# Performance work log

Measured on AMD Instinct MI355X. Metric: run time of the kernel, lower is better.

## Reference

```python
import jax
import jax.numpy as jnp
from jax import lax

D_MODEL = 1024
BATCH = 8
SEQ = 4096
DEPTH = 2

CTX_LEN = 256
GRID_W = 64
N_MOD = 6
RMS_EPS = 1e-6
NEG_INF = -1e30
D_POOL = D_MODEL // 2
POOL_WINDOWS = (2, 4, 8, 16)
D_POOL_GROUP = D_POOL // len(POOL_WINDOWS)
NA_HEAD_DIM = 64
D_NA = D_MODEL - D_POOL
NA_HEADS = D_NA // NA_HEAD_DIM
WIN_R = 8
WIN_C = 16
D_IN_EVEN = D_POOL + 3 * D_NA
RW_HEAD = 64
RW_HEADS = D_MODEL // RW_HEAD
DECAY_LORA = 64
AAA_LORA = 64
GATE_LORA = 128
GN_EPS = 64e-5
D_FF = 4 * D_MODEL


def rms_norm(x, g):
    xf = x.astype(jnp.float32)
    y = xf * lax.rsqrt(jnp.mean(xf * xf, axis=-1, keepdims=True) + RMS_EPS)
    return (y * g.astype(jnp.float32)).astype(x.dtype)


def modulate(h, shift, scale):
    return h * (1 + scale) + shift


def squared_relu_mlp(h, w1, w2):
    return jnp.square(jax.nn.relu(h @ w1)) @ w2


def split_heads(t, n_heads, head_dim):
    return t.reshape(t.shape[0], t.shape[1], n_heads, head_dim)


def pool_mixer(u, pool_w, pool_scale):
    L = u.shape[1]
    uf = u.astype(jnp.float32)
    cs = jnp.concatenate([jnp.zeros_like(uf[:, :1]), jnp.cumsum(uf, axis=1)], axis=1)
    t = jnp.arange(L)
    outs = []
    for gi, w in enumerate(POOL_WINDOWS):
        lo = jnp.clip(t - w // 2, 0, L)
        hi = jnp.clip(t + w // 2, 0, L)
        sl = slice(gi * D_POOL_GROUP, (gi + 1) * D_POOL_GROUP)
        csg = cs[..., sl]
        mean = (jnp.take(csg, hi, axis=1) - jnp.take(csg, lo, axis=1)) / (hi - lo).astype(jnp.float32)[None, :, None]
        outs.append((mean - uf[..., sl]).astype(u.dtype) @ pool_w[gi])
    return jnp.concatenate(outs, axis=-1) * pool_scale


def context_attention(q, k, v):
    B, L = q.shape[:2]
    s = jnp.einsum('bqhd,bkhd->bhqk', q, k).astype(jnp.float32) * (NA_HEAD_DIM ** -0.5)
    p = jax.nn.softmax(s, axis=-1).astype(v.dtype)
    return jnp.einsum('bhqk,bkhd->bqhd', p, v).reshape(B, L, D_NA)


def neighbourhood_attention(q, k, v, k_ctx, v_ctx, rpb):
    B, L = q.shape[:2]
    rows = L // GRID_W
    kr = min(WIN_R, rows)
    scale = NA_HEAD_DIM ** -0.5
    grid = lambda t: t.reshape(B, rows, GRID_W, NA_HEADS, NA_HEAD_DIM)
    qg, kg, vg = grid(q), grid(k), grid(v)
    col = jnp.arange(GRID_W)
    c_start = jnp.clip(col - WIN_C // 2, 0, GRID_W - WIN_C)
    col_ok = (col[None, :] >= c_start[:, None]) & (col[None, :] < c_start[:, None] + WIN_C)
    dc_idx = jnp.clip(col[None, :] - col[:, None], -(WIN_C - 1), WIN_C - 1) + WIN_C - 1
    rpb_c = rpb.astype(jnp.float32)[:, :, dc_idx]

    def row_block(args):
        q_row, r = args
        start = jnp.clip(r - kr // 2, 0, rows - kr)
        k_band = lax.dynamic_slice_in_dim(kg, start, kr, axis=1)
        v_band = lax.dynamic_slice_in_dim(vg, start, kr, axis=1)
        s_lat = jnp.einsum('bqhd,brkhd->bhqrk', q_row, k_band).astype(jnp.float32) * scale
        dr_idx = start + jnp.arange(kr) - r + WIN_R - 1
        bias = jnp.take(rpb_c, dr_idx, axis=1).transpose(0, 2, 1, 3)
        s_lat = jnp.where(col_ok[:, None, :], s_lat + bias, NEG_INF)
        s_ctx = jnp.einsum('bqhd,bchd->bhqc', q_row, k_ctx).astype(jnp.float32) * scale
        s = jnp.concatenate([s_lat.reshape(B, NA_HEADS, GRID_W, kr * GRID_W), s_ctx], axis=-1)
        p = jax.nn.softmax(s, axis=-1).astype(v.dtype)
        p_lat = p[..., :kr * GRID_W].reshape(B, NA_HEADS, GRID_W, kr, GRID_W)
        p_ctx = p[..., kr * GRID_W:]
        return (jnp.einsum('bhqrk,brkhd->bqhd', p_lat, v_band)
                + jnp.einsum('bhqc,bchd->bqhd', p_ctx, v_ctx))

    out = lax.map(row_block, (jnp.moveaxis(qg, 1, 0), jnp.arange(rows)))
    return jnp.moveaxis(out, 0, 1).reshape(B, L, D_NA)


def even_mixer(h, hc, w_in, w_out, pool_w, pool_scale, rpb, with_ctx):
    heads = lambda t: split_heads(t, NA_HEADS, NA_HEAD_DIM)
    u = h @ w_in
    q = heads(u[..., D_POOL:D_POOL + D_NA])
    k = heads(u[..., D_POOL + D_NA:D_POOL + 2 * D_NA])
    v = heads(u[..., D_POOL + 2 * D_NA:])
    if with_ctx:
        uc = hc @ w_in
        kv_c = uc[..., D_POOL + D_NA:]
    else:
        kv_c = hc @ w_in[:, D_POOL + D_NA:]
    k_c, v_c = heads(kv_c[..., :D_NA]), heads(kv_c[..., D_NA:])
    y = jnp.concatenate([pool_mixer(u[..., :D_POOL], pool_w, pool_scale),
                         neighbourhood_attention(q, k, v, k_c, v_c, rpb)], axis=-1) @ w_out
    if with_ctx:
        yc = jnp.concatenate([pool_mixer(uc[..., :D_POOL], pool_w, pool_scale),
                              context_attention(heads(uc[..., D_POOL:D_POOL + D_NA]), k_c, v_c)], axis=-1) @ w_out
    else:
        yc = None
    return y, yc


def centred_shift(x):
    prev = jnp.pad(x[:, :-1], ((0, 0), (1, 0), (0, 0)))
    nxt = jnp.pad(x[:, 1:], ((0, 0), (0, 1), (0, 0)))
    return 0.5 * (prev + nxt) - x


def rwkv_features(h, mu, wr, wk, wv, w0, w1, w2, a0, a1, a2, g1, g2, k_k, k_a, with_rg):
    B, L, _ = h.shape
    heads = lambda t: split_heads(t, RW_HEADS, RW_HEAD).astype(jnp.float32)
    xx = centred_shift(h)
    mix = lambda j: h + xx * mu[j]
    xw, xk, xv, xa = mix(1), mix(2), mix(3), mix(4)
    k = xk @ wk
    v = heads(xv @ wv)
    kk = heads(k * k_k)
    kk = kk * lax.rsqrt(jnp.maximum(jnp.sum(kk * kk, axis=-1, keepdims=True), 1e-24))
    kh = heads(k)
    k_a_h = k_a.reshape(RW_HEADS, RW_HEAD).astype(jnp.float32)
    dirs = []
    for d in range(2):
        w_raw = heads(w0[d] + jnp.tanh(xw @ w1[d]) @ w2[d])
        decay = jnp.exp(-jnp.exp(-jax.nn.softplus(-w_raw) - 0.5))
        a = jax.nn.sigmoid(heads(a0[d] + (xa @ a1[d]) @ a2[d]))
        k_d = kh * (1 + (a - 1) * k_a_h)
        dirs.append((decay, k_d, a))
    if with_rg:
        r = heads(mix(0) @ wr)
        g = jax.nn.sigmoid(mix(5) @ g1) @ g2
    else:
        r, g = None, None
    return v, kk, dirs, r, g


def wkv_scan(s0, decay, k, v, kk, a, r, reverse):
    tm = lambda t: jnp.moveaxis(t.astype(jnp.float32), 1, 0)
    emit = r is not None
    xs = (tm(decay), tm(k), tm(v), tm(kk), tm(kk * a)) + ((tm(r),) if emit else ())

    def step(S, inp):
        w_t, k_t, v_t, kk_t, kka_t = inp[:5]
        S = (S * w_t[:, :, None, :]
             - jnp.einsum('bhij,bhj->bhi', S, kk_t)[..., None] * kka_t[:, :, None, :]
             + v_t[..., None] * k_t[:, :, None, :])
        y = jnp.einsum('bhij,bhj->bhi', S, inp[5]) if emit else None
        return S, y

    S, ys = lax.scan(step, s0, xs, reverse=reverse)
    return S, (jnp.moveaxis(ys, 0, 1) if emit else None)


def rwkv_readout(y, r, k_sum, v, g, r_k, ln_g, ln_b, wo, dtype):
    B, L = y.shape[:2]
    mean = jnp.mean(y, axis=-1, keepdims=True)
    var = jnp.mean(jnp.square(y - mean), axis=-1, keepdims=True)
    yn = ((y - mean) * lax.rsqrt(var + GN_EPS)).reshape(B, L, D_MODEL) * ln_g + ln_b
    bonus = (jnp.sum(r * k_sum * r_k.astype(jnp.float32), axis=-1, keepdims=True) * v).reshape(B, L, D_MODEL)
    return ((yn + bonus) * g).astype(dtype) @ wo


def odd_mixer(h, hc, mu, wr, wk, wv, wo, w0, w1, w2, a0, a1, a2, g1, g2, k_k, k_a, r_k, ln_g, ln_b, with_ctx):
    feat = lambda t, rg: rwkv_features(t, mu, wr, wk, wv, w0, w1, w2, a0, a1, a2, g1, g2, k_k, k_a, rg)
    v, kk, dirs, r, g = feat(h, True)
    v_c, kk_c, dirs_c, r_c, g_c = feat(hc, with_ctx)
    s0 = jnp.zeros((h.shape[0], RW_HEADS, RW_HEAD, RW_HEAD), jnp.float32)
    ys, ys_c = [], []
    for d, reverse in enumerate((False, True)):
        decay_c, k_dc, a_c = dirs_c[d]
        s_ctx, y_c = wkv_scan(s0, decay_c, k_dc, v_c, kk_c, a_c, r_c, reverse)
        decay, k_d, a = dirs[d]
        _, y_d = wkv_scan(s_ctx, decay, k_d, v, kk, a, r, reverse)
        ys.append(y_d)
        ys_c.append(y_c)
    y = rwkv_readout(ys[0] + ys[1], r, dirs[0][1] + dirs[1][1], v, g, r_k, ln_g, ln_b, wo, h.dtype)
    if with_ctx:
        yc = rwkv_readout(ys_c[0] + ys_c[1], r_c, dirs_c[0][1] + dirs_c[1][1], v_c, g_c, r_k, ln_g, ln_b, wo, hc.dtype)
    else:
        yc = None
    return y, yc


def setup_inputs(seed: int = 0) -> dict:
    key = jax.random.key(seed)
    ks = iter(jax.random.split(key, 40))
    n_even = (DEPTH + 1) // 2
    n_odd = DEPTH // 2
    D = D_MODEL
    nrm = lambda shape, s: jax.random.normal(next(ks), shape, jnp.float32) * s
    return {
        "x": nrm((BATCH, SEQ, D), 1.0),
        "c": nrm((BATCH, D), 1.0),
        "ctx": nrm((BATCH, CTX_LEN, D), 1.0),
        "c_ctx": nrm((D,), 1.0),
        "ada_w": nrm((DEPTH, D, N_MOD * D), 0.5 * D ** -0.5),
        "ada_b": nrm((DEPTH, N_MOD * D), 0.02),
        "norm_g": 1.0 + nrm((DEPTH, 4, D), 0.1),
        "mlp_w1": nrm((DEPTH, D, D_FF), D ** -0.5),
        "mlp_w2": nrm((DEPTH, D_FF, D), D_FF ** -0.5),
        "ev_w_in": nrm((n_even, D, D_IN_EVEN), D ** -0.5),
        "ev_w_out": nrm((n_even, D, D), D ** -0.5),
        "ev_pool_w": nrm((n_even, len(POOL_WINDOWS), D_POOL_GROUP, D_POOL_GROUP), D_POOL_GROUP ** -0.5),
        "ev_pool_scale": 1.0 + nrm((n_even, D_POOL), 0.1),
        "ev_rpb": nrm((n_even, NA_HEADS, 2 * WIN_R - 1, 2 * WIN_C - 1), 0.1),
        "rw_mu": jax.random.uniform(next(ks), (n_odd, 6, D), jnp.float32),
        "rw_wr": nrm((n_odd, D, D), D ** -0.5),
        "rw_wk": nrm((n_odd, D, D), D ** -0.5),
        "rw_wv": nrm((n_odd, D, D), D ** -0.5),
        "rw_wo": nrm((n_odd, D, D), D ** -0.5),
        "rw_w0": -2.0 + nrm((n_odd, 2, D), 0.5),
        "rw_w1": nrm((n_odd, 2, D, DECAY_LORA), D ** -0.5),
        "rw_w2": nrm((n_odd, 2, DECAY_LORA, D), 0.1 * DECAY_LORA ** -0.5),
        "rw_a0": nrm((n_odd, 2, D), 0.1),
        "rw_a1": nrm((n_odd, 2, D, AAA_LORA), D ** -0.5),
        "rw_a2": nrm((n_odd, 2, AAA_LORA, D), 0.1 * AAA_LORA ** -0.5),
        "rw_g1": nrm((n_odd, D, GATE_LORA), D ** -0.5),
        "rw_g2": nrm((n_odd, GATE_LORA, D), GATE_LORA ** -0.5),
        "rw_kk": 0.85 + nrm((n_odd, D), 0.05),
        "rw_ka": 1.0 + nrm((n_odd, D), 0.05),
        "rw_rk": nrm((n_odd, RW_HEADS, RW_HEAD), 0.1),
        "rw_lng": 1.0 + nrm((n_odd, D), 0.1),
        "rw_lnb": nrm((n_odd, D), 0.01),
    }


def reference(x, c, ctx, c_ctx, ada_w, ada_b, norm_g, mlp_w1, mlp_w2,
              ev_w_in, ev_w_out, ev_pool_w, ev_pool_scale, ev_rpb,
              rw_mu, rw_wr, rw_wk, rw_wv, rw_wo, rw_w0, rw_w1, rw_w2,
              rw_a0, rw_a1, rw_a2, rw_g1, rw_g2, rw_kk, rw_ka, rw_rk, rw_lng, rw_lnb):
# ... rest of the reference not shown
```

## Files before the change

### kernel.hip

```cpp
#include <hip/hip_runtime.h>
#include <hip/hip_cooperative_groups.h>
#include <cstdio>
namespace cg = cooperative_groups;

typedef _Float16 half_t;
typedef _Float16 h8 __attribute__((ext_vector_type(8)));
typedef _Float16 h4 __attribute__((ext_vector_type(4)));
typedef _Float16 h2 __attribute__((ext_vector_type(2)));
typedef float f4 __attribute__((ext_vector_type(4)));

#define RL 32768
#define RC 2048
#define RT 34816
#define MIB (1ull << 20)
#define OFF_WIN (0 * MIB)
#define OFF_WOUT (4 * MIB)
#define OFF_M1 (7 * MIB)
#define OFF_M2 (23 * MIB)
#define OFF_WR (39 * MIB)
#define OFF_WK (41 * MIB)
#define OFF_WV (43 * MIB)
#define OFF_WO (45 * MIB)
#define OFF_L1 (47 * MIB)
#define OFF_W2 (48 * MIB)
#define OFF_A2 (48 * MIB + 256 * 1024)
#define OFF_G2 (48 * MIB + 512 * 1024)
#define OFF_MOD (49 * MIB)
#define OFF_BN (50 * MIB)
#define OFF_XC (54 * MIB)
#define OFF_A0 (62 * MIB)
#define OFF_A1 (130 * MIB)
#define OFF_BIG (198 * MIB)
#define OFF_U OFF_BIG
#define OFF_Z (334 * MIB)
#define OFF_F OFF_BIG
#define OFF_RR OFF_BIG
#define OFF_KK (266 * MIB)
#define OFF_VV (334 * MIB)
#define OFF_L (402 * MIB)
#define OFF_G OFF_BIG
#define OFF_Z1 (266 * MIB)

#define SMEM_BYTES 151552

struct P {
  const float *x, *c, *ctx, *c_ctx, *ada_w, *ada_b, *norm_g, *mlp_w1, *mlp_w2, *ev_w_in, *ev_w_out, *ev_pool_w,
      *ev_pool_scale, *ev_rpb, *rw_mu, *rw_wr, *rw_wk, *rw_wv, *rw_wo, *rw_w0, *rw_w1, *rw_w2, *rw_a0, *rw_a1, *rw_a2,
      *rw_g1, *rw_g2, *rw_kk, *rw_ka, *rw_rk, *rw_lng, *rw_lnb;
  float* out;
  char* ws;
};

__device__ __forceinline__ int tidx() { int v = threadIdx.x; asm volatile("" : "+v"(v)); return v; }
__device__ __forceinline__ int bidx() { int v = blockIdx.x; asm volatile("" : "+s"(v)); return v; }
__device__ __forceinline__ size_t opaque_zero() { size_t z = 0; asm volatile("" : "+s"(z)); return z; }
__device__ __forceinline__ float opaque_f(float v) { asm volatile("" : "+v"(v)); return v; }
__device__ __forceinline__ float sigm(float x) { return 1.f / (1.f + __expf(-x)); }
__device__ __forceinline__ float bperm(float v, int srclane) {
  return __builtin_bit_cast(float, __builtin_amdgcn_ds_bpermute(srclane << 2, __builtin_bit_cast(int, v)));
}
template <int CTRL>
__device__ __forceinline__ float dpp(float x) {
  return __builtin_bit_cast(float, __builtin_amdgcn_mov_dpp(__builtin_bit_cast(int, x), CTRL, 0xf, 0xf, true));
}
__device__ __forceinline__ float red4(float x) { x += dpp<0xB1>(x); x += dpp<0x4E>(x); return x; }
__device__ __forceinline__ float red8(float x) { x = red4(x); x += dpp<0x141>(x); return x; }
__device__ __forceinline__ float red16(float x) { x = red8(x); x += dpp<0x140>(x); return x; }
__device__ __forceinline__ float wave_sum(float v, int lane) {
  v = red16(v);
  v += bperm(v, lane ^ 16);
  v += bperm(v, lane ^ 32);
  return v;
}

struct GemmTile {
  const half_t* A; const half_t* A2; const float* mu; int lda;
  const half_t* Bt; int ldb; int K;
  half_t* C; int ldc; int epi;
  int row0, col0;
  const P* pp;
};

template <bool MIX>
__device__ __forceinline__ void gemm_tile(const GemmTile& g, char* smem) {
  half_t* As = (half_t*)smem;
  half_t* Bs = (half_t*)(smem + 73728);
  const int tid = tidx(), lane = tid & 63, w = tid >> 6;
  const int wm = w >> 1, wn = w & 1, lr = lane & 15, lq = lane >> 4;
  const int ldr = tid >> 3, ldk = (tid & 7) * 8;
  f4 acc[4][4];
#pragma unroll
  for (int i = 0; i < 4; ++i)
#pragma unroll
    for (int j = 0; j < 4; ++j) acc[i][j] = (f4){0.f, 0.f, 0.f, 0.f};
  uint4 ra0, ra1, ra2, ra3, rb0, rb1;
  uint4 rx0, rx1, rx2, rx3;
  float4 mu0, mu1;
  const int nk = g.K >> 6;
  const half_t* Ap = g.A + (size_t)ldr * g.lda + ldk;
  const half_t* A2p = MIX ? g.A2 + (size_t)ldr * g.lda + ldk : nullptr;
  const float* mup = MIX ? g.mu + ldk : nullptr;
  const half_t* Bp = g.Bt + (size_t)ldr * g.ldb + ldk;
  const size_t astep = (size_t)64 * g.lda, bstep = (size_t)64 * g.ldb;
  half_t* asw = As + ldr * 72 + ldk;
  half_t* bsw = Bs + ldr * 72 + ldk;
  const half_t* asr = As + (wm * 64 + lr) * 72 + lq * 8;
  const half_t* bsr = Bs + (wn * 64 + lr) * 72 + lq * 8;

#define GLOAD(kt)                                              \
  {                                                            \
    const int k0 = (kt) * 64;                                  \
    ra0 = *(const uint4*)(Ap + k0);                            \
    ra1 = *(const uint4*)(Ap + astep + k0);                    \
    ra2 = *(const uint4*)(Ap + 2 * astep + k0);                \
    ra3 = *(const uint4*)(Ap + 3 * astep + k0);                \
    rb0 = *(const uint4*)(Bp + k0);                            \
    rb1 = *(const uint4*)(Bp + bstep + k0);                    \
    if (MIX) {                                                 \
      rx0 = *(const uint4*)(A2p + k0);                         \
      rx1 = *(const uint4*)(A2p + astep + k0);                 \
      rx2 = *(const uint4*)(A2p + 2 * astep + k0);             \
      rx3 = *(const uint4*)(A2p + 3 * astep + k0);             \
      mu0 = *(const float4*)(mup + k0);                        \
      mu1 = *(const float4*)(mup + k0 + 4);                    \
    }                                                          \
  }
#define MIXV(r, x) __builtin_bit_cast(uint4, (h8)(__builtin_bit_cast(h8, r) + __builtin_bit_cast(h8, x) * m))
#define SSTORE(buf)                                            \
  {                                                            \
    half_t* as = asw + (buf) * (256 * 72);                     \
    half_t* bs = bsw + (buf) * (128 * 72);                     \
    if (MIX) {                                                 \
      h8 m;                                                    \
      m[0] = (half_t)mu0.x; m[1] = (half_t)mu0.y; m[2] = (half_t)mu0.z; m[3] = (half_t)mu0.w; \
      m[4] = (half_t)mu1.x; m[5] = (half_t)mu1.y; m[6] = (half_t)mu1.z; m[7] = (half_t)mu1.w; \
      ra0 = MIXV(ra0, rx0); ra1 = MIXV(ra1, rx1); ra2 = MIXV(ra2, rx2); ra3 = MIXV(ra3, rx3); \
    }                                                          \
    *(uint4*)(as) = ra0;                                       \
    *(uint4*)(as + 64 * 72) = ra1;                             \
    *(uint4*)(as + 128 * 72) = ra2;                            \
    *(uint4*)(as + 192 * 72) = ra3;                            \
    *(uint4*)(bs) = rb0;                                       \
    *(uint4*)(bs + 64 * 72) = rb1;                             \
  }

  GLOAD(0);
  SSTORE(0);
  __syncthreads();
  for (int kt = 0; kt < nk; ++kt) {
    const bool more = kt + 1 < nk;
    if (more) GLOAD(kt + 1);
    __builtin_amdgcn_sched_barrier(0);
    {
      const half_t* as = asr + (kt & 1) * (256 * 72);
      const half_t* bs = bsr + (kt & 1) * (128 * 72);
#pragma unroll
      for (int ks = 0; ks < 2; ++ks) {
        h8 a[4], b[4];
#pragma unroll
        for (int i = 0; i < 4; ++i) {
          a[i] = *(const h8*)(as + i * 16 * 72 + ks * 32);
          b[i] = *(const h8*)(bs + i * 16 * 72 + ks * 32);
        }
#pragma unroll
        for (int mt = 0; mt < 4; ++mt)
#pragma unroll
          for (int nt = 0; nt < 4; ++nt)
            acc[mt][nt] = __builtin_amdgcn_mfma_f32_16x16x32_f16(b[nt], a[mt], acc[mt][nt], 0, 0, 0);
      }
    }
    if (more) SSTORE((kt + 1) & 1);
    __syncthreads();
  }
#undef GLOAD
#undef SSTORE
#undef MIXV
#pragma unroll
  for (int mt = 0; mt < 4; ++mt) {
    half_t* cp = g.C + (size_t)(wm * 64 + mt * 16 + lr) * g.ldc + wn * 64 + lq * 4;
#pragma unroll
    for (int nt = 0; nt < 4; ++nt) {
      h4 o;
#pragma unroll
      for (int j = 0; j < 4; ++j) {
        float v = acc[mt][nt][j];
        if (g.epi == 1) { v = fmaxf(v, 0.f); v = v * v; }
        else if (g.epi == 2) v = 1.f - 2.f / (__expf(2.f * v) + 1.f);
        else if (g.epi == 3) v = sigm(v);
        o[j] = (half_t)v;
      }
      *(h4*)(cp + nt * 16) = o;
    }
  }
}

__device__ __forceinline__ void gemm_tile2(const GemmTile& g, char* smem) {
  half_t* As = (half_t*)smem;
  half_t* Bs = (half_t*)(smem + 73728);
  const int tid = tidx(), lane = tid & 63, w = tid >> 6;
  const int wm = w >> 1, wn = w & 1, lr = lane & 15, lq = lane >> 4;
  const int ldr = tid >> 3, ldk = (tid & 7) * 8;
  f4 acc[4][4];
#pragma unroll
  for (int i = 0; i < 4; ++i)
#pragma unroll
    for (int j = 0; j < 4; ++j) acc[i][j] = (f4){0.f, 0.f, 0.f, 0.f};
  uint4 xa0, xa1, xa2, xa3, xb0, xb1;
  uint4 ya0, ya1, ya2, ya3, yb0, yb1;
  const int nk = g.K >> 6;
  const half_t* Ap = g.A + (size_t)ldr * g.lda + ldk;
  const half_t* Bp = g.Bt + (size_t)ldr * g.ldb + ldk;
  const size_t astep = (size_t)64 * g.lda, bstep = (size_t)64 * g.ldb;
  half_t* asw = As + ldr * 72 + ldk;
  half_t* bsw = Bs + ldr * 72 + ldk;
  const half_t* asr = As + (wm * 64 + lr) * 72 + lq * 8;
  const half_t* bsr = Bs + (wn * 64 + lr) * 72 + lq * 8;
#define GLD(S, kt)                                   \
  {                                                  \
    const int k0 = (kt) * 64;                        \
    S##a0 = *(const uint4*)(Ap + k0);                \
    S##a1 = *(const uint4*)(Ap + astep + k0);        \
    S##a2 = *(const uint4*)(Ap + 2 * astep + k0);    \
    S##a3 = *(const uint4*)(Ap + 3 * astep + k0);    \
    S##b0 = *(const uint4*)(Bp + k0);                \
    S##b1 = *(const uint4*)(Bp + bstep + k0);        \
  }
#define SST(S, buf)                                  \
  {                                                  \
    half_t* as = asw + (buf) * (256 * 72);           \
    half_t* bs = bsw + (buf) * (128 * 72);           \
    *(uint4*)(as) = S##a0;                           \
    *(uint4*)(as + 64 * 72) = S##a1;                 \
    *(uint4*)(as + 128 * 72) = S##a2;                \
    *(uint4*)(as + 192 * 72) = S##a3;                \
    *(uint4*)(bs) = S##b0;                           \
    *(uint4*)(bs + 64 * 72) = S##b1;                 \
  }
#define CMP(buf)                                                                                     \
  {                                                                                                  \
    const half_t* as = asr + (buf) * (256 * 72);                                                     \
    const half_t* bs = bsr + (buf) * (128 * 72);                                                     \
    _Pragma("unroll") for (int ks = 0; ks < 2; ++ks) {                                               \
      h8 a[4], b[4];                                                                                 \
      _Pragma("unroll") for (int i = 0; i < 4; ++i) {                                                \
        a[i] = *(const h8*)(as + i * 16 * 72 + ks * 32);                                             \
        b[i] = *(const h8*)(bs + i * 16 * 72 + ks * 32);                                             \
      }                                                                                              \
      _Pragma("unroll") for (int mt = 0; mt < 4; ++mt)                                               \
        _Pragma("unroll") for (int nt = 0; nt < 4; ++nt)                                             \
          acc[mt][nt] = __builtin_amdgcn_mfma_f32_16x16x32_f16(b[nt], a[mt], acc[mt][nt], 0, 0, 0);  \
    }                                                                                                \
  }
  GLD(x, 0);
  SST(x, 0);
  if (nk > 1) GLD(x, 1);
  if (nk > 2) GLD(y, 2);
  __syncthreads();
  for (int kt = 0; kt < nk; kt += 2) {
    CMP(0);
    if (kt + 1 < nk) SST(x, 1);
    if (kt + 3 < nk) GLD(x, kt + 3);
    __syncthreads();
    CMP(1);
    if (kt + 2 < nk) SST(y, 0);
    if (kt + 4 < nk) GLD(y, kt + 4);
    __syncthreads();
  }
#undef GLD
#undef SST
#undef CMP
#pragma unroll
  for (int mt = 0; mt < 4; ++mt) {
    half_t* cp = g.C + (size_t)(wm * 64 + mt * 16 + lr) * g.ldc + wn * 64 + lq * 4;
#pragma unroll
    for (int nt = 0; nt < 4; ++nt) {
      h4 o;
#pragma unroll
      for (int j = 0; j < 4; ++j) {
        float v = acc[mt][nt][j];
        if (g.epi == 1) { v = fmaxf(v, 0.f); v = v * v; }
        o[j] = (half_t)v;
      }
      *(h4*)(cp + nt * 16) = o;
    }
  }
}

__device__ __forceinline__ void gemm_tile3(const GemmTile& g, char* smem) {
  const int tid = tidx(), lane = tid & 63, w = tid >> 6;
  const int wm = w >> 1, wn = w & 1, lr = lane & 15, lq = lane >> 4;
  f4 acc[4][4];
#pragma unroll
  for (int i = 0; i < 4; ++i)
#pragma unroll
    for (int j = 0; j < 4; ++j) acc[i][j] = (f4){0.f, 0.f, 0.f, 0.f};
  const int nk = g.K >> 6;
  const int lrow = lane >> 3, lslot = lane & 7;
  const half_t* Ag[4];
  const half_t* Bg[2];
#pragma unroll
  for (int i = 0; i < 4; ++i) {
    const int row = (w * 4 + i) * 8 + lrow;
    Ag[i] = g.A + (size_t)row * g.lda + ((lslot ^ ((row >> 1) & 7)) * 8);
  }
#pragma unroll
  for (int i = 0; i < 2; ++i) {
    const int row = (w * 2 + i) * 8 + lrow;
    Bg[i] = g.Bt + (size_t)row * g.ldb + ((lslot ^ ((row >> 1) & 7)) * 8);
  }
  char* aw = smem + (w * 4) * 1024 + lane * 16;
  char* bw = smem + 32768 + (w * 2) * 1024 + lane * 16;
  const int swz = (lr >> 1) & 7;
  const int ko0 = ((0 + lq) ^ swz) * 16, ko1 = ((4 + lq) ^ swz) * 16;
  const char* ar = smem + (wm * 64 + lr) * 128;
  const char* br = smem + 32768 + (wn * 64 + lr) * 128;
#define ISSUE(kt, st)                                                                                      \
  {                                                                                                        \
    _Pragma("unroll") for (int i = 0; i < 4; ++i)                                                          \
      __builtin_amdgcn_global_load_lds((const unsigned*)(Ag[i] + (kt) * 64), (unsigned*)(aw + (st) * 49152 + i * 1024), 16, 0, 0); \
    _Pragma("unroll") for (int i = 0; i < 2; ++i)                                                          \
      __builtin_amdgcn_global_load_lds((const unsigned*)(Bg[i] + (kt) * 64), (unsigned*)(bw + (st) * 49152 + i * 1024), 16, 0, 0); \
  }
  ISSUE(0, 0);
  if (nk > 1) {
    ISSUE(1, 1);
    asm volatile("s_waitcnt vmcnt(6)" ::: "memory");
  } else {
    asm volatile("s_waitcnt vmcnt(0)" ::: "memory");
  }
  __builtin_amdgcn_s_barrier();
// ... 892 lines not shown
  half_t* Yd = (half_t*)(ws + (dir ? OFF_A1 : OFF_A0));
  float* BN = (float*)(ws + OFF_BN) + (size_t)dir * RL * 16;

  auto grow = [&](int pp) -> int {
    if (pp < 256) return RL + b * 256 + (dir ? 255 - pp : pp);
    const int t = pp - 256;
    return b * 4096 + (dir ? 4095 - t : t);
  };

  auto prep = [&](int c) {
    char* cs = smem + w * CS_BYTES;
    half_t* G_ = (half_t*)(cs + CS_G);
    half_t* R_ = (half_t*)(cs + CS_R);
    half_t* AT = (half_t*)(cs + CS_AT);
    half_t* BT = (half_t*)(cs + CS_BT);
    half_t* VT = (half_t*)(cs + CS_VT);
    half_t* Mm = (half_t*)(cs + CS_M);
    half_t* Bm = (half_t*)(cs + CS_BM);
    half_t* Cm = (half_t*)(cs + CS_CM);
    half_t* Dm = (half_t*)(cs + CS_DM);
    float* Pref = (float*)(cs + CS_PREF);
    float* Pend = (float*)(cs + CS_PEND);
    char* scr = smem + SCR_BASE + w * SCR_BYTES;
    half_t* A_ = (half_t*)scr;
    half_t* B_ = (half_t*)(scr + 2304);
    float* Am = (float*)(scr + 4608);
    const bool lat = c >= 16;
    const int p0 = c * 16;
    const int rowA = grow(p0 + lr);
    const half_t* lp = Lp + (size_t)rowA * 384 + dir * 64 + lq * 8;
    const h8 aw0 = *(const h8*)(lp), aw1 = *(const h8*)(lp + 32);
    const h8 aa0 = *(const h8*)(lp + 128), aa1 = *(const h8*)(lp + 160);
    float ss[4], bp[4];
    int rows[4];
#pragma unroll
    for (int j = 0; j < 4; ++j) { ss[j] = 0.f; bp[j] = 0.f; rows[j] = grow(p0 + lq * 4 + j); }
#pragma unroll
    for (int nt = 0; nt < 4; ++nt) {
      const int ch = h * 64 + nt * 16 + lr;
      const float kkc = p.rw_kk[ch];
#pragma unroll
      for (int j = 0; j < 4; ++j) {
        const float k = (float)KKp[(size_t)rows[j] * 1024 + ch];
        ss[j] += (k * kkc) * (k * kkc);
      }
    }
    float inv[4];
#pragma unroll
    for (int j = 0; j < 4; ++j) inv[j] = rsqrtf(fmaxf(red16(ss[j]), 1e-24f));
#pragma unroll 1
    for (int nt = 0; nt < 4; ++nt) {
      const int ch = h * 64 + nt * 16 + lr;
      const half_t* w2p = (const half_t*)(ws + OFF_W2) + (size_t)dir * 65536 + (size_t)ch * 64 + lq * 8;
      const half_t* a2p = (const half_t*)(ws + OFF_A2) + (size_t)dir * 65536 + (size_t)ch * 64 + lq * 8;
      const h8 bw0 = *(const h8*)(w2p), bw1 = *(const h8*)(w2p + 32);
      const h8 ba0 = *(const h8*)(a2p), ba1 = *(const h8*)(a2p + 32);
      const float w0c = p.rw_w0[dir * 1024 + ch], a0c = p.rw_a0[dir * 1024 + ch];
      const float kkc = p.rw_kk[ch], kac = p.rw_ka[ch], rkc = p.rw_rk[ch];
      f4 cwv = (f4){0.f, 0.f, 0.f, 0.f}, cav = (f4){0.f, 0.f, 0.f, 0.f};
      cwv = __builtin_amdgcn_mfma_f32_16x16x32_f16(aw0, bw0, cwv, 0, 0, 0);
      cwv = __builtin_amdgcn_mfma_f32_16x16x32_f16(aw1, bw1, cwv, 0, 0, 0);
      cav = __builtin_amdgcn_mfma_f32_16x16x32_f16(aa0, ba0, cav, 0, 0, 0);
      cav = __builtin_amdgcn_mfma_f32_16x16x32_f16(aa1, ba1, cav, 0, 0, 0);
      h4 vq;
      float ev[4], avv[4], rv[4], kv[4];
#pragma unroll
      for (int j = 0; j < 4; ++j) {
        const size_t gi = (size_t)rows[j] * 1024 + ch;
        kv[j] = (float)KKp[gi];
        vq[j] = VVp[gi];
        rv[j] = lat ? (float)RRp[gi] : 0.f;
        ev[j] = 0.60653066f * sigm(cwv[j] + w0c);
        avv[j] = sigm(cav[j] + a0c);
        bp[j] += rv[j] * kv[j] * rkc * (dir == 0 ? (2.f - 2.f * kac + kac * avv[j]) : kac * avv[j]);
      }
      *(h4*)(VT + (nt * 16 + lr) * 16 + lq * 4) = vq;
      float cum[4];
      cum[0] = ev[0];
      cum[1] = cum[0] + ev[1];
      cum[2] = cum[1] + ev[2];
      cum[3] = cum[2] + ev[3];
      const float t1 = bperm(cum[3], (lane - 16) & 63), t2 = bperm(cum[3], (lane - 32) & 63), t3 = bperm(cum[3], (lane - 48) & 63);
      const float off = (lq >= 1 ? t1 : 0.f) + (lq >= 2 ? t2 : 0.f) + (lq >= 3 ? t3 : 0.f);
#pragma unroll
      for (int j = 0; j < 4; ++j) cum[j] += off;
      const float ref = bperm(cum[3], 16 + lr);
      const float end = bperm(cum[3], 48 + lr);
      if (lq == 0) {
        Pref[nt * 16 + lr] = __expf(-ref);
        Pend[nt * 16 + lr] = __expf(-(end - ref));
      }
      h4 aq, bq;
#pragma unroll
      for (int j = 0; j < 4; ++j) {
        const float d = cum[j] - ref;
        const float E1 = __expf(d), E2 = __expf(-d), E3 = __expf(ev[j] - d);
        const float k = kv[j];
        const float kk = k * kkc * inv[j];
        const float kd = k * (1.f + (avv[j] - 1.f) * kac);
        const half_t ga = (half_t)(kk * E3);
        const half_t ro = (half_t)(rv[j] * E2);
        const half_t al = (half_t)(kk * avv[j] * E1);
        const half_t be = (half_t)(kd * E1);
        const int o = (lq * 4 + j) * 72 + nt * 16 + lr;
        G_[o] = ga; R_[o] = ro; A_[o] = al; B_[o] = be;
        aq[j] = al; bq[j] = be;
      }
      *(h4*)(AT + (nt * 16 + lr) * 16 + lq * 4) = aq;
      *(h4*)(BT + (nt * 16 + lr) * 16 + lq * 4) = bq;
    }
#pragma unroll
    for (int j = 0; j < 4; ++j) {
      const float bpr = red16(bp[j]);
      if (lat && lr == 0) BN[(size_t)rows[j] * 16 + h] = bpr;
    }
    asm volatile("s_waitcnt lgkmcnt(0)" ::: "memory");
    f4 am = (f4){0.f, 0.f, 0.f, 0.f}, bm = am, cm = am, dm = am;
#pragma unroll
    for (int ks = 0; ks < 2; ++ks) {
      const h8 fa = *(const h8*)(A_ + lr * 72 + ks * 32 + lq * 8);
      const h8 fb = *(const h8*)(B_ + lr * 72 + ks * 32 + lq * 8);
      const h8 fg = *(const h8*)(G_ + lr * 72 + ks * 32 + lq * 8);
      const h8 fr = *(const h8*)(R_ + lr * 72 + ks * 32 + lq * 8);
      am = __builtin_amdgcn_mfma_f32_16x16x32_f16(fa, fg, am, 0, 0, 0);
      bm = __builtin_amdgcn_mfma_f32_16x16x32_f16(fb, fg, bm, 0, 0, 0);
      cm = __builtin_amdgcn_mfma_f32_16x16x32_f16(fa, fr, cm, 0, 0, 0);
      dm = __builtin_amdgcn_mfma_f32_16x16x32_f16(fb, fr, dm, 0, 0, 0);
    }
    h4 bmh, cmh, dmh;
#pragma unroll
    for (int j = 0; j < 4; ++j) {
      const int u = lq * 4 + j;
      am[j] = u < lr ? am[j] : 0.f;
      bmh[j] = (half_t)(u < lr ? bm[j] : 0.f);
      cmh[j] = (half_t)(u <= lr ? cm[j] : 0.f);
      dmh[j] = (half_t)(u <= lr ? dm[j] : 0.f);
    }
    *(h4*)(Bm + lr * 16 + lq * 4) = bmh;
    *(h4*)(Cm + lr * 16 + lq * 4) = cmh;
    *(h4*)(Dm + lr * 16 + lq * 4) = dmh;
    *(f4*)(Am + lr * 16 + lq * 4) = am;
    asm volatile("s_waitcnt lgkmcnt(0)" ::: "memory");
    float m[16];
#pragma unroll
    for (int t = 0; t < 16; ++t) {
      float acc = (t == lr) ? 1.f : 0.f;
#pragma unroll
      for (int u4 = 0; u4 < 4; ++u4) {
        if (u4 * 4 < t) {
          const f4 rw = *(const f4*)(Am + t * 16 + u4 * 4);
#pragma unroll
          for (int k = 0; k < 4; ++k)
            if (u4 * 4 + k < t) acc -= rw[k] * m[u4 * 4 + k];
        }
      }
      m[t] = acc;
    }
    if (lq == 0) {
#pragma unroll
      for (int t = 0; t < 16; ++t) Mm[t * 16 + lr] = (half_t)m[t];
    }
  };

  f4 Sacc[4];
#pragma unroll
  for (int jt = 0; jt < 4; ++jt) Sacc[jt] = (f4){0.f, 0.f, 0.f, 0.f};

  for (int sc = 0; sc < 34; ++sc) {
    prep(sc * 8 + w);
    __syncthreads();
    if (w < 4) {
      for (int cc = 0; cc < 8; ++cc) {
        const int c = sc * 8 + cc;
        const char* cs = smem + cc * CS_BYTES;
        const half_t* G_ = (const half_t*)(cs + CS_G);
        const half_t* R_ = (const half_t*)(cs + CS_R);
        const half_t* AT = (const half_t*)(cs + CS_AT);
        const half_t* BT = (const half_t*)(cs + CS_BT);
        const half_t* VT = (const half_t*)(cs + CS_VT);
        const half_t* Mm = (const half_t*)(cs + CS_M);
        const half_t* Bm = (const half_t*)(cs + CS_BM);
        const half_t* Cm = (const half_t*)(cs + CS_CM);
        const half_t* Dm = (const half_t*)(cs + CS_DM);
        const float* Pref = (const float*)(cs + CS_PREF);
        const float* Pend = (const float*)(cs + CS_PEND);
#pragma unroll
        for (int jt = 0; jt < 4; ++jt) Sacc[jt] = Sacc[jt] * *(const f4*)(Pref + jt * 16 + lq * 4);
        h8 bS[2];
#pragma unroll
        for (int ks = 0; ks < 2; ++ks)
#pragma unroll
          for (int k = 0; k < 4; ++k) {
            bS[ks][k] = (half_t)Sacc[2 * ks][k];
            bS[ks][4 + k] = (half_t)Sacc[2 * ks + 1][k];
          }
        const h4 vt = *(const h4*)(VT + (16 * w + lr) * 16 + lq * 4);
        f4 rhs = (f4){0.f, 0.f, 0.f, 0.f};
#pragma unroll
        for (int ks = 0; ks < 2; ++ks) {
          const h4 g0 = *(const h4*)(G_ + lr * 72 + (2 * ks) * 16 + lq * 4);
          const h4 g1 = *(const h4*)(G_ + lr * 72 + (2 * ks + 1) * 16 + lq * 4);
          h8 gf;
          gf[0] = g0[0]; gf[1] = g0[1]; gf[2] = g0[2]; gf[3] = g0[3];
          gf[4] = g1[0]; gf[5] = g1[1]; gf[6] = g1[2]; gf[7] = g1[3];
          rhs = __builtin_amdgcn_mfma_f32_16x16x32_f16(gf, bS[ks], rhs, 0, 0, 0);
        }
        {
          f4 r16 = (f4){0.f, 0.f, 0.f, 0.f};
          r16 = __builtin_amdgcn_mfma_f32_16x16x16f16(*(const h4*)(Bm + lr * 16 + lq * 4), vt, r16, 0, 0, 0);
          rhs = rhs + r16;
        }
        h4 rh;
#pragma unroll
        for (int k = 0; k < 4; ++k) rh[k] = (half_t)rhs[k];
        f4 av = (f4){0.f, 0.f, 0.f, 0.f};
        av = __builtin_amdgcn_mfma_f32_16x16x16f16(*(const h4*)(Mm + lr * 16 + lq * 4), rh, av, 0, 0, 0);
        h4 na;
#pragma unroll
        for (int k = 0; k < 4; ++k) na[k] = (half_t)(-av[k]);
        if (c >= 16) {
          f4 y = (f4){0.f, 0.f, 0.f, 0.f};
#pragma unroll
          for (int ks = 0; ks < 2; ++ks) {
            const h4 g0 = *(const h4*)(R_ + lr * 72 + (2 * ks) * 16 + lq * 4);
            const h4 g1 = *(const h4*)(R_ + lr * 72 + (2 * ks + 1) * 16 + lq * 4);
            h8 gf;
            gf[0] = g0[0]; gf[1] = g0[1]; gf[2] = g0[2]; gf[3] = g0[3];
            gf[4] = g1[0]; gf[5] = g1[1]; gf[6] = g1[2]; gf[7] = g1[3];
            y = __builtin_amdgcn_mfma_f32_16x16x32_f16(gf, bS[ks], y, 0, 0, 0);
          }
          f4 y16 = (f4){0.f, 0.f, 0.f, 0.f};
          y16 = __builtin_amdgcn_mfma_f32_16x16x16f16(*(const h4*)(Cm + lr * 16 + lq * 4), na, y16, 0, 0, 0);
          y16 = __builtin_amdgcn_mfma_f32_16x16x16f16(*(const h4*)(Dm + lr * 16 + lq * 4), vt, y16, 0, 0, 0);
          y = y + y16;
#pragma unroll
          for (int k = 0; k < 4; ++k) {
            const int row = grow(c * 16 + lq * 4 + k);
            Yd[(size_t)row * 1024 + h * 64 + 16 * w + lr] = (half_t)y[k];
          }
        }
#pragma unroll
        for (int jt = 0; jt < 4; ++jt) {
          Sacc[jt] = __builtin_amdgcn_mfma_f32_16x16x16f16(*(const h4*)(AT + (jt * 16 + lr) * 16 + lq * 4), na, Sacc[jt], 0, 0, 0);
          Sacc[jt] = __builtin_amdgcn_mfma_f32_16x16x16f16(*(const h4*)(BT + (jt * 16 + lr) * 16 + lq * 4), vt, Sacc[jt], 0, 0, 0);
          Sacc[jt] = Sacc[jt] * *(const f4*)(Pend + jt * 16 + lq * 4);
        }
      }
    }
    __syncthreads();
  }
}

__device__ void phase_readout(const P& p) {
  const int lane = tidx() & 63;
  const int gw = bidx() * 8 + (tidx() >> 6), stride = gridDim.x * 8;
  char* ws = (p.ws + opaque_zero());
  const half_t* Y0 = (const half_t*)(ws + OFF_A0);
  const half_t* Y1 = (const half_t*)(ws + OFF_A1);
  const half_t* VVp = (const half_t*)(ws + OFF_VV);
  const half_t* Gp = (const half_t*)(ws + OFF_G);
  const float* BN0 = (const float*)(ws + OFF_BN);
  const float* BN1 = BN0 + (size_t)RL * 16;
  half_t* Z1 = (half_t*)(ws + OFF_Z1);
  const int c0 = lane * 16, head = lane >> 2;
  for (int row = gw; row < RL; row += stride) {
    const size_t o = (size_t)row * 1024 + c0;
    float y[16], vv[16], gg[16];
#pragma unroll
    for (int hh = 0; hh < 2; ++hh) {
      const h8 a = *(const h8*)(Y0 + o + hh * 8);
      const h8 bq = *(const h8*)(Y1 + o + hh * 8);
      const h8 v = *(const h8*)(VVp + o + hh * 8);
      const h8 g = *(const h8*)(Gp + o + hh * 8);
#pragma unroll
      for (int i = 0; i < 8; ++i) {
        y[hh * 8 + i] = (float)a[i] + (float)bq[i];
        vv[hh * 8 + i] = (float)v[i];
        gg[hh * 8 + i] = (float)g[i];
      }
    }
    float s = 0.f;
#pragma unroll
    for (int i = 0; i < 16; ++i) s += y[i];
    s = red4(s);
    const float mean = s * (1.f / 64.f);
    float q = 0.f;
#pragma unroll
    for (int i = 0; i < 16; ++i) { const float d = y[i] - mean; q += d * d; }
    q = red4(q);
    const float rstd = rsqrtf(q * (1.f / 64.f) + 64e-5f);
    const float bonus = BN0[(size_t)row * 16 + head] + BN1[(size_t)row * 16 + head];
    h8 o0, o1;
#pragma unroll
    for (int i = 0; i < 16; ++i) {
      const float lg = p.rw_lng[c0 + i], lb = p.rw_lnb[c0 + i];
      const float r = ((y[i] - mean) * rstd * lg + lb + bonus * vv[i]) * gg[i];
      if (i < 8) o0[i] = (half_t)r; else o1[i - 8] = (half_t)r;
    }
    *(h8*)(Z1 + o) = o0;
    *(h8*)(Z1 + o + 8) = o1;
  }
}

#define NPHASE 18
__global__ void __launch_bounds__(512) mega(P p_in, int ph_lo, int ph_hi) {
  __shared__ __attribute__((aligned(16))) char smem[SMEM_BYTES];
  cg::grid_group grid = cg::this_grid();
  const P& p = p_in;
  for (int ph = ph_lo; ph < ph_hi; ++ph) {
    char* ws = p_in.ws + opaque_zero();
    int kind = 2, arg = 0;
    size_t oA = 0, oB = 0, oC = 0;
    int lda = 1024, ldb = 1024, K = 1024, ldc = 1024, epi = 0, nMt = 136, nNt = 8, feat = 0;
    switch (ph) {
      case 0: kind = 0; break;
      case 1: kind = 1; arg = 0; break;
      case 2: oA = OFF_A0; oB = OFF_WIN; oC = OFF_U; ldc = 2048; nNt = 8; feat = 2; break;
      case 3: kind = 3; break;
      case 4: oA = OFF_Z; oB = OFF_WOUT; oC = OFF_A1; nNt = 4; feat = 3; break;
      case 5: kind = 1; arg = 1; break;
      case 6: oA = OFF_A0; oB = OFF_M1; oC = OFF_F; ldc = 4096; nNt = 16; epi = 1; feat = 3; break;
      case 7: oA = OFF_F; lda = 4096; oB = OFF_M2; ldb = 4096; K = 4096; oC = OFF_A1; nNt = 4; feat = 3; break;
      case 8: kind = 1; arg = 2; break;
      case 9: kind = 4; break;
      case 10: oA = OFF_A0; oB = OFF_WR; oC = OFF_RR; nNt = 27; feat = 1; break;
      case 11: kind = 5; break;
      case 12: oA = OFF_L + 512; lda = 384; oB = OFF_G2; ldb = 128; K = 128; oC = OFF_Z1; nMt = 128; epi = 5; break;
      case 13: oA = OFF_Z1; oB = OFF_WO; oC = OFF_A1; nMt = 128; nNt = 4; feat = 3; break;
      case 14: kind = 1; arg = 3; break;
      case 15: oA = OFF_A0; oB = OFF_M1 + 8 * MIB; oC = OFF_F; ldc = 4096; nNt = 16; epi = 1; nMt = 128; feat = 3; break;
      case 16: oA = OFF_F; lda = 4096; oB = OFF_M2 + 8 * MIB; ldb = 4096; K = 4096; oC = OFF_A1; nMt = 128; nNt = 4; feat = 3; break;
      default: kind = 1; arg = 4; break;
    }
    if (kind == 2) {
      gemm_phase(p, (const half_t*)(ws + oA), lda, (const half_t*)(ws + oB), ldb, K, (half_t*)(ws + oC), ldc, epi, nMt, nNt, feat, smem);
    } else if (kind == 1) {
      phase_rowwise(p, arg);
    } else if (kind == 0) {
      phase_prep(p, smem);
    } else if (kind == 3) {
      for (int it = bidx(); it < 2176 + 1088; it += gridDim.x) {
        if (it < 2176) attn_item(p, it, smem); else pool_item(p, it - 2176);
      }
    } else if (kind == 4) {
      phase_shift(p);
    } else if (kind == 5) {
      for (int it = bidx(); it < 256; it += gridDim.x) scan_item(p, it, smem);
    } else {
      phase_readout(p);
    }
    if (ph + 1 < ph_hi) grid.sync();
  }
}

extern "C" void kernel_launch(void* const* d_in, const int* in_sizes, int n_in, void* d_out, int out_size, void* d_ws,
                              size_t ws_size, hipStream_t stream) {
  P p{};
  const float** pp = (const float**)&p;
  for (int i = 0; i < 32; ++i) pp[i] = (const float*)d_in[i];
  p.out = (float*)d_out;
  p.ws = (char*)d_ws;
  static int grid_blocks = 0;
  if (!grid_blocks) {
    int dev = 0, cus = 0, per_cu = 0;
    (void)hipGetDevice(&dev);
    (void)hipDeviceGetAttribute(&cus, hipDeviceAttributeMultiprocessorCount, dev);
    (void)hipOccupancyMaxActiveBlocksPerMultiprocessor(&per_cu, mega, 512, 0);
    if (per_cu < 1) per_cu = 1;
    grid_blocks = cus * per_cu;
  }
  int lo = 0, hi = NPHASE;
  void* args[] = {&p, &lo, &hi};
  hipError_t e = hipLaunchCooperativeKernel((void*)mega, dim3(grid_blocks), dim3(512), args, 0, stream);
  if (e != hipSuccess) fprintf(stderr, "cooperative launch failed: %s (grid %d)\n", hipGetErrorString(e), grid_blocks);
}
```

Before: 3.939 ms.

## Replace cooperative grid.sync with hierarchical per-XCD atomic barrier

Swaps the cooperative-groups grid barrier between phases for a custom two-level barrier. Blocks first count arrivals on a per-XCD counter, then one block per XCD arrives on a global top counter, and each level spins on its own generation word. The first phase boundary still uses grid.sync so every block's XCD registration is visible before the counts are read. The aim is to cut barrier latency and cross-die atomic contention across the 17 phase boundaries. It adds a host-side memset of the barrier words each launch and a spin-timeout escape that could silently break synchronization if a timeout fires.

Measured after the change: 3.902 ms. No clear change (-0.9%).

```diff
diff --git a/kernel.hip b/kernel.hip
--- a/kernel.hip
+++ b/kernel.hip
@@ -26,6 +26,7 @@
 #define OFF_A2 (48 * MIB + 256 * 1024)
 #define OFF_G2 (48 * MIB + 512 * 1024)
 #define OFF_MOD (49 * MIB)
+#define OFF_XBAR (49 * MIB + 768 * 1024)
 #define OFF_BN (50 * MIB)
 #define OFF_XC (54 * MIB)
 #define OFF_A0 (62 * MIB)
@@ -1524,10 +1525,72 @@
   }
 }
 
+#define XB_TMO      128
+#define XB_XCNT(j)  (256  + 64 * (j))
+#define XB_XSUB(j)  (1280 + 64 * (j))
+#define XB_XGEN(j)  (2304 + 64 * (j))
+#define XB_TOP      3328
+#define XB_TOPGEN   3392
+#define XCD_BAR_WORDS 3456
+#define XB_SPIN_CAP (1u << 18)
+#define LAS __attribute__((address_space(3)))
+__device__ __forceinline__ unsigned xb_ld(unsigned* q) { return __hip_atomic_load(q, __ATOMIC_RELAXED, __HIP_MEMORY_SCOPE_AGENT); }
+__device__ __forceinline__ unsigned xb_add(unsigned* q, unsigned v) { return __hip_atomic_fetch_add(q, v, __ATOMIC_RELAXED, __HIP_MEMORY_SCOPE_AGENT); }
+__device__ __forceinline__ unsigned xb_xcc_id() { return (unsigned)__builtin_amdgcn_s_getreg((3 << 11) | 20) & 0xFu; }
+#define XB_SPIN(cond, bar) do { unsigned _sp = 0; while (cond) { __builtin_amdgcn_s_sleep(1); \
+    if ((++_sp & 255u) == 0u) { if (xb_ld(&(bar)[XB_TMO])) break; if (_sp > XB_SPIN_CAP) { atomicAdd(&(bar)[XB_TMO], 1u); break; } } } } while (0)
+__device__ __forceinline__ void xcd_barrier_complete(unsigned* bar, unsigned x, unsigned& nloc, unsigned& nx) {
+  const unsigned G = gridDim.x;
+  unsigned sum, cnt, mine, sp = 0u;
+  for (;;) {
+    sum = 0u; cnt = 0u; mine = 0u;
+#pragma unroll
+    for (unsigned j = 0; j < 16; ++j) { const unsigned c = xb_ld(&bar[XB_XCNT(j)]); sum += c; cnt += (c > 0u) ? 1u : 0u; mine = (j == x) ? c : mine; }
+    if (sum == G) break;
+    __builtin_amdgcn_s_sleep(1);
+    if ((++sp & 255u) == 0u) { if (xb_ld(&bar[XB_TMO])) break; if (sp > XB_SPIN_CAP) { atomicAdd(&bar[XB_TMO], 1u); break; } }
+  }
+  nloc = mine > 0u ? mine : 1u; nx = cnt > 0u ? cnt : 1u;
+}
+__device__ __forceinline__ void xcd_barrier(unsigned* bar, volatile LAS unsigned* st) {
+  asm volatile("s_waitcnt vmcnt(0)" ::: "memory");
+  __syncthreads();
+  if (tidx() == 0) {
+    __builtin_amdgcn_s_waitcnt(0);
+    const unsigned x = xb_xcc_id();
+    unsigned nloc = st[0], nx = st[1];
+    if (nloc == 0u) { xcd_barrier_complete(bar, x, nloc, nx); st[0] = nloc; st[1] = nx; }
+    const unsigned old = xb_add(&bar[XB_XSUB(x)], 1u);
+    const unsigned gen = old / nloc;
+    if (old + 1u == (gen + 1u) * nloc) {
+      __builtin_amdgcn_fence(__ATOMIC_RELEASE, "agent");
+      asm volatile("s_waitcnt vmcnt(0)" ::: "memory");
+      const unsigned og = xb_add(&bar[XB_TOP], 1u);
+      const unsigned tg = og / nx;
+      if (og + 1u == (tg + 1u) * nx) xb_add(&bar[XB_TOPGEN], 1u);
+      else XB_SPIN(xb_ld(&bar[XB_TOPGEN]) == tg, bar);
+      __builtin_amdgcn_fence(__ATOMIC_ACQUIRE, "agent");
+      xb_add(&bar[XB_XGEN(x)], 1u);
+      asm volatile("s_waitcnt vmcnt(0)" ::: "memory");
+    } else {
+      XB_SPIN(xb_ld(&bar[XB_XGEN(x)]) == gen, bar);
+      __builtin_amdgcn_fence(__ATOMIC_ACQUIRE, "agent");
+      asm volatile("s_waitcnt vmcnt(0)" ::: "memory");
+    }
+  }
+  __syncthreads();
+}
+
 #define NPHASE 18
 __global__ void __launch_bounds__(512) mega(P p_in, int ph_lo, int ph_hi) {
   __shared__ __attribute__((aligned(16))) char smem[SMEM_BYTES];
   cg::grid_group grid = cg::this_grid();
+  __shared__ uint4 xb_words;
+  if (tidx() == 0) {
+    xb_words = make_uint4(0u, 0u, 0u, 0u);
+    (void)xb_add(&((unsigned*)(p_in.ws + OFF_XBAR))[XB_XCNT(xb_xcc_id())], 1u);
+  }
+  __syncthreads();
   const P& p = p_in;
   for (int ph = ph_lo; ph < ph_hi; ++ph) {
     char* ws = p_in.ws + opaque_zero();
@@ -1571,7 +1634,10 @@
     } else {
       phase_readout(p);
     }
-    if (ph + 1 < ph_hi) grid.sync();
+    if (ph + 1 < ph_hi) {
+      if (ph == ph_lo) grid.sync();
+      else xcd_barrier((unsigned*)(p.ws + opaque_zero() + OFF_XBAR), (volatile LAS unsigned*)&xb_words);
+    }
   }
 }
 
@@ -1591,6 +1657,7 @@
     if (per_cu < 1) per_cu = 1;
     grid_blocks = cus * per_cu;
   }
+  (void)hipMemsetAsync((char*)d_ws + OFF_XBAR, 0, XCD_BAR_WORDS * sizeof(unsigned), stream);
   int lo = 0, hi = NPHASE;
   void* args[] = {&p, &lo, &hi};
   hipError_t e = hipLaunchCooperativeKernel((void*)mega, dim3(grid_blocks), dim3(512), args, 0, stream);
```
